# Kernel optimization log

Measured on AMD Instinct MI355X. Metric: run time of the kernel, lower is better.

The kernel has to match this reference:

```python
"""One layer of a hybrid streaming-encoder trunk (Hymba-style parallel head groups).

Inputs:  x (BATCH, SEQ, D_MODEL) float32, mem (BATCH, MEM_TOKENS, D_MODEL) float32, plus weights.
Output:  (BATCH, SEQ, D_MODEL) float32.

Layer = three sandwich-normalised residual sub-layers:
  1. token mixing: RMSNorm -> one combined input projection whose columns are split into
     an S5 diagonal-SSM channel-group branch (32 groups x 16 ch, 64-dim complex state each)
     and a forgetting-attention (FoX) head group (8 heads x 64) -> per-branch RMSNorm ->
     concatenation -> one output projection -> RMSNorm -> residual add
  2. cross-attention (4 heads) into 256 memory tokens -> RMSNorm -> residual add
  3. SwiGLU FFN -> RMSNorm -> residual add
All frame mixers are causal at frame level (hence also chunk-causal for CHUNK = 64).
"""
import math
import jax, jax.numpy as jnp
from jax import lax

D_MODEL = 1024
BATCH = 8
SEQ = 4096
DEPTH = 1

MEM_TOKENS = 256

SSM_WIDTH = D_MODEL // 2
SSM_GROUP_CH = 16
SSM_GROUPS = SSM_WIDTH // SSM_GROUP_CH
SSM_STATE = 64
FOX_WIDTH = D_MODEL - SSM_WIDTH
FOX_HEAD_DIM = 64
FOX_HEADS = FOX_WIDTH // FOX_HEAD_DIM
Q_BLOCK = 128
IN_PROJ_COLS = SSM_WIDTH + 3 * FOX_WIDTH + FOX_HEADS

XA_HEADS = 4
XA_HEAD_DIM = D_MODEL // XA_HEADS

FFN_HIDDEN = int(math.ceil(8 * D_MODEL / 3 / 256) * 256)

RMS_EPS = 1e-6
NEG_INF = -1e30
DT_MIN = 1e-3
DT_MAX = 1e-1


def rms_norm(x, g):
    xf = x.astype(jnp.float32)
    y = xf * lax.rsqrt(jnp.mean(xf * xf, axis=-1, keepdims=True) + RMS_EPS)
    return (y * g.astype(jnp.float32)).astype(x.dtype)


def s5_mixer(u, a_re, a_im, log_dt, b_re, b_im, c_re, c_im, d_skip, glu_w, glu_b):
    """S5 diagonal SSM per channel group. u: (B, S, SSM_WIDTH) -> (B, S, SSM_WIDTH)."""
    bsz, seq, _ = u.shape
    uf = u.astype(jnp.float32).reshape(bsz, seq, SSM_GROUPS, SSM_GROUP_CH)
    a = lax.complex(a_re.astype(jnp.float32), a_im.astype(jnp.float32))
    dt = jnp.exp(log_dt.astype(jnp.float32))[:, None]
    a_bar = jnp.exp(a * dt)
    b = lax.complex(b_re.astype(jnp.float32), b_im.astype(jnp.float32))
    b_bar = ((a_bar - 1.0) / a)[..., None] * b
    bu = jnp.einsum('bsgi,gni->bsgn', uf.astype(jnp.complex64), b_bar)
    a_seq = jnp.broadcast_to(a_bar, bu.shape)

    def combine(left, right):
        a_l, x_l = left
        a_r, x_r = right
        return a_l * a_r, a_r * x_l + x_r

    _, states = lax.associative_scan(combine, (a_seq, bu), axis=1)
    c = lax.complex(c_re.astype(jnp.float32), c_im.astype(jnp.float32))
    y = jnp.real(jnp.einsum('bsgn,gin->bsgi', states, c))
    y = y + d_skip.astype(jnp.float32).reshape(SSM_GROUPS, SSM_GROUP_CH) * uf
    y = y.reshape(bsz, seq, SSM_WIDTH)
    g = jax.nn.gelu(y)
    out = g * jax.nn.sigmoid(g @ glu_w.astype(jnp.float32) + glu_b.astype(jnp.float32))
    return out.astype(u.dtype)


def forgetting_attention(q, k, v, f_logit):
    """FoX attention. q,k,v: (B, S, H, Dh); f_logit: (B, S, H). Frame-causal."""
    bsz, seq, heads, hd = q.shape
    scale = 1.0 / math.sqrt(hd)
    cum_log_f = jnp.cumsum(jax.nn.log_sigmoid(f_logit.astype(jnp.float32)), axis=1)
    cum_log_f = jnp.transpose(cum_log_f, (0, 2, 1))
    outs = []
    for blk in range(seq // Q_BLOCK):
        q0 = blk * Q_BLOCK
        k_end = q0 + Q_BLOCK
        qb = q[:, q0:k_end]
        kb = k[:, :k_end]
        vb = v[:, :k_end]
        s = jnp.einsum('bqhd,bkhd->bhqk', qb, kb).astype(jnp.float32) * scale
        bias = cum_log_f[:, :, q0:k_end, None] - cum_log_f[:, :, None, :k_end]
        q_pos = q0 + jnp.arange(Q_BLOCK)
        k_pos = jnp.arange(k_end)
        mask = q_pos[:, None] >= k_pos[None, :]
        s = jnp.where(mask, s + bias, NEG_INF)
        p = jax.nn.softmax(s, axis=-1)
        outs.append(jnp.einsum('bhqk,bkhd->bqhd', p.astype(v.dtype), vb))
    return jnp.concatenate(outs, axis=1)


def memory_cross_attention(h, mem_n, wq, wkv, wo):
    bsz, seq, _ = h.shape
    m = mem_n.shape[1]
    q = (h @ wq).reshape(bsz, seq, XA_HEADS, XA_HEAD_DIM)
    kv = mem_n @ wkv
    k = kv[..., :D_MODEL].reshape(bsz, m, XA_HEADS, XA_HEAD_DIM)
    v = kv[..., D_MODEL:].reshape(bsz, m, XA_HEADS, XA_HEAD_DIM)
    s = jnp.einsum('bqhd,bmhd->bhqm', q, k).astype(jnp.float32) / math.sqrt(XA_HEAD_DIM)
    p = jax.nn.softmax(s, axis=-1)
    o = jnp.einsum('bhqm,bmhd->bqhd', p.astype(v.dtype), v).reshape(bsz, seq, D_MODEL)
    return o @ wo


def swiglu(h, w_gate, w_up, w_down):
    return (jax.nn.silu(h @ w_gate) * (h @ w_up)) @ w_down


def setup_inputs(seed: int = 0) -> dict:
    key = jax.random.key(seed)
    ks = jax.random.split(key, 40)
    f32 = jnp.float32

    def dense(k, fan_in, shape):
        return jax.random.normal(k, shape, f32) * fan_in ** -0.5

    def gain(k, n):
        return jnp.ones((n,), f32) + 0.02 * jax.random.normal(k, (n,), f32)

    n_idx = jnp.arange(SSM_STATE, dtype=f32)
    a_re = -0.5 + 0.01 * jax.random.normal(ks[4], (SSM_GROUPS, SSM_STATE), f32)
    a_im = math.pi * n_idx[None, :] + 0.01 * jax.random.normal(ks[5], (SSM_GROUPS, SSM_STATE), f32)
    log_dt = jax.random.uniform(ks[6], (SSM_GROUPS,), f32, math.log(DT_MIN), math.log(DT_MAX))
    b_scale = (2.0 * SSM_GROUP_CH) ** -0.5
    c_scale = (2.0 * SSM_STATE) ** -0.5
    return {
        "x": jax.random.normal(ks[0], (BATCH, SEQ, D_MODEL), f32),
        "mem": jax.random.normal(ks[1], (BATCH, MEM_TOKENS, D_MODEL), f32),
        "mix_pre_g": gain(ks[2], D_MODEL),
        "w_in": dense(ks[3], D_MODEL, (D_MODEL, IN_PROJ_COLS)),
        "ssm_a_re": a_re,
        "ssm_a_im": a_im,
        "ssm_log_dt": log_dt,
        "ssm_b_re": jax.random.normal(ks[7], (SSM_GROUPS, SSM_STATE, SSM_GROUP_CH), f32) * b_scale,
        "ssm_b_im": jax.random.normal(ks[8], (SSM_GROUPS, SSM_STATE, SSM_GROUP_CH), f32) * b_scale,
        "ssm_c_re": jax.random.normal(ks[9], (SSM_GROUPS, SSM_GROUP_CH, SSM_STATE), f32) * c_scale,
        "ssm_c_im": jax.random.normal(ks[10], (SSM_GROUPS, SSM_GROUP_CH, SSM_STATE), f32) * c_scale,
        "ssm_d": jax.random.normal(ks[11], (SSM_WIDTH,), f32),
        "ssm_glu_w": dense(ks[12], SSM_WIDTH, (SSM_WIDTH, SSM_WIDTH)),
        "ssm_glu_b": 0.01 * jax.random.normal(ks[13], (SSM_WIDTH,), f32),
        "fox_f_bias": jax.random.uniform(ks[14], (FOX_HEADS,), f32, 1.0, 4.0),
        "ssm_out_g": gain(ks[15], SSM_WIDTH),
        "fox_out_g": gain(ks[16], FOX_WIDTH),
        "w_out": dense(ks[17], D_MODEL, (D_MODEL, D_MODEL)),
        "mix_post_g": gain(ks[18], D_MODEL),
        "xa_pre_g": gain(ks[19], D_MODEL),
        "mem_g": gain(ks[20], D_MODEL),
        "xa_wq": dense(ks[21], D_MODEL, (D_MODEL, D_MODEL)),
        "xa_wkv": dense(ks[22], D_MODEL, (D_MODEL, 2 * D_MODEL)),
        "xa_wo": dense(ks[23], D_MODEL, (D_MODEL, D_MODEL)),
        "xa_post_g": gain(ks[24], D_MODEL),
        "ffn_pre_g": gain(ks[25], D_MODEL),
        "w_gate": dense(ks[26], D_MODEL, (D_MODEL, FFN_HIDDEN)),
        "w_up": dense(ks[27], D_MODEL, (D_MODEL, FFN_HIDDEN)),
        "w_down": dense(ks[28], FFN_HIDDEN, (FFN_HIDDEN, D_MODEL)),
        "ffn_post_g": gain(ks[29], D_MODEL),
    }


def reference(x, mem, mix_pre_g, w_in, ssm_a_re, ssm_a_im, ssm_log_dt, ssm_b_re, ssm_b_im,
              ssm_c_re, ssm_c_im, ssm_d, ssm_glu_w, ssm_glu_b, fox_f_bias, ssm_out_g, fox_out_g,
              w_out, mix_post_g, xa_pre_g, mem_g, xa_wq, xa_wkv, xa_wo, xa_post_g,
              ffn_pre_g, w_gate, w_up, w_down, ffn_post_g):
    bsz, seq, _ = x.shape
    mem_n = rms_norm(mem, mem_g)
    for _layer in range(DEPTH):
        h = rms_norm(x, mix_pre_g)
        proj = h @ w_in
        o0 = SSM_WIDTH
        u = proj[..., :o0]
        q = proj[..., o0:o0 + FOX_WIDTH].reshape(bsz, seq, FOX_HEADS, FOX_HEAD_DIM)
        k = proj[..., o0 + FOX_WIDTH:o0 + 2 * FOX_WIDTH].reshape(bsz, seq, FOX_HEADS, FOX_HEAD_DIM)
        v = proj[..., o0 + 2 * FOX_WIDTH:o0 + 3 * FOX_WIDTH].reshape(bsz, seq, FOX_HEADS, FOX_HEAD_DIM)
        f_logit = proj[..., o0 + 3 * FOX_WIDTH:] + fox_f_bias

        y_ssm = s5_mixer(u, ssm_a_re, ssm_a_im, ssm_log_dt, ssm_b_re, ssm_b_im,
                         ssm_c_re, ssm_c_im, ssm_d, ssm_glu_w, ssm_glu_b)
        y_fox = forgetting_attention(q, k, v, f_logit).reshape(bsz, seq, FOX_WIDTH)
        y_mix = jnp.concatenate([rms_norm(y_ssm, ssm_out_g), rms_norm(y_fox, fox_out_g)], axis=-1)
        x = x + rms_norm(y_mix @ w_out, mix_post_g)

        h = rms_norm(x, xa_pre_g)
        x = x + rms_norm(memory_cross_attention(h, mem_n, xa_wq, xa_wkv, xa_wo), xa_post_g)

        h = rms_norm(x, ffn_pre_g)
        x = x + rms_norm(swiglu(h, w_gate, w_up, w_down), ffn_post_g)
    return x
```

## Files before the change

kernel.hip:

```cpp
#include <hip/hip_runtime.h>
#include <hip/hip_cooperative_groups.h>
#include <hip/hip_bf16.h>
#include <cstdio>
#include <cstdint>
#include <cmath>
namespace cg = cooperative_groups;

#ifndef MK_COOP
#define MK_COOP 1
#endif

#define LAS __attribute__((address_space(3)))
#define GAS __attribute__((address_space(1)))

namespace pg8 {
typedef unsigned short bf16_t;
typedef short bf16x8 __attribute__((ext_vector_type(8)));
typedef float f32x4 __attribute__((ext_vector_type(4)));
typedef float f32x2 __attribute__((ext_vector_type(2)));
typedef unsigned u32x4 __attribute__((ext_vector_type(4)));
typedef unsigned u32x2 __attribute__((ext_vector_type(2)));
constexpr int BM = 256, BK = 64, HALF = 128, HTB = HALF * BK * 2, STAGE_BYTES = 8 * HTB, NXCD = 8, WGM = 8;

__host__ __device__ __forceinline__ int lds_byte(int r, int c) { const int st = (r >> 4) * 2 + (c >> 5), rr = r & 15, cc = c & 31, ob = rr * 64 + cc * 2; return st * 1024 + (ob ^ (((ob >> 9) & 1) << 5)); }
__host__ __device__ __forceinline__ void stage_rc(int b, int& R, int& C) { const int st = b / 1024, sb = b % 1024, swz = sb ^ (((sb >> 9) & 1) << 5); R = (st >> 1) * 16 + swz / 64; C = (st & 1) * 32 + (swz % 64) / 2; }
__host__ __device__ __forceinline__ int perm32(int rho) { const int n = rho >> 4, i = rho & 15; return 8 * (i >> 2) + 4 * n + (i & 3); }

struct Unit { int pm, pn, z; const char* a; const char* b; };
struct Gemm { int lda, ldb, K; };

__device__ __forceinline__ unsigned cvt_pk_bf16(float lo, float hi) { unsigned r; asm volatile("v_cvt_pk_bf16_f32 %0, %1, %2" : "=v"(r) : "v"(lo), "v"(hi)); return r; }
__device__ __forceinline__ void store8(bf16_t* p, f32x4 v0, f32x4 v1) { u32x4 w; w.x = cvt_pk_bf16(v0[0], v0[1]); w.y = cvt_pk_bf16(v0[2], v0[3]); w.z = cvt_pk_bf16(v1[0], v1[1]); w.w = cvt_pk_bf16(v1[2], v1[3]); *(u32x4*)p = w; }
__device__ __forceinline__ float bf_lo(unsigned w) { return __uint_as_float(w << 16); }
__device__ __forceinline__ float bf_hi(unsigned w) { return __uint_as_float(w & 0xffff0000u); }
__device__ __forceinline__ float fsigmoid(float z) { return __builtin_amdgcn_rcpf(1.0f + __builtin_amdgcn_exp2f(-1.4426950408889634f * z)); }
__device__ __forceinline__ float gelu_tanh(float y) { const float z2 = 1.5957691216057308f * (y + 0.044715f * y * y * y); return y * fsigmoid(z2); }

enum { MODE_MN = 0, MODE_SSM = 1, MODE_XS = 2, MODE_XPV = 3 };
template <int MODE> struct Sched {
    int nunits, G, c, nM, nN; const char* A; const char* B; size_t a_tile, b_tile;
    __device__ __forceinline__ bool next(int i, Unit& u) const {
        const long L = (long)i * G + c; if (L >= nunits) return false;
        if (MODE == MODE_MN) {
            int wgid = (int)L; const int nwg = nunits; { const int q = nwg / NXCD, r = nwg % NXCD, xcd = wgid % NXCD, off = wgid / NXCD; wgid = (xcd < r ? xcd * (q + 1) : r * (q + 1) + (xcd - r) * q) + off; }
            const int nig = WGM * nN, gid = wgid / nig, fm = gid * WGM, gsz = (nM - fm) < WGM ? (nM - fm) : WGM;
            u.pm = fm + ((wgid % nig) % gsz); u.pn = (wgid % nig) / gsz; u.z = 0;
            u.a = A + (size_t)u.pm * a_tile; u.b = B + (size_t)u.pn * b_tile;
        } else if (MODE == MODE_SSM) {
            const int g = (int)L >> 3, b = (int)L & 7; u.pm = b; u.pn = 0; u.z = g;
            u.a = A + (size_t)(g * 2048 + b * 256) * 384 * 2; u.b = B + (size_t)g * b_tile;
        } else if (MODE == MODE_XS) {
            const int h = (int)L & 3, pm = (int)L >> 2; u.pm = pm; u.pn = h; u.z = 0;
            u.a = A + ((size_t)pm * 256 * 1024 + h * 256) * 2; u.b = B + ((size_t)(pm >> 4) * 256 * 1024 + h * 256) * 2;
        } else {
            const int h = (int)L & 3, pm = (int)L >> 2; u.pm = pm; u.pn = h; u.z = 0;
            u.a = A + ((size_t)pm * 256 * 1024 + h * 256) * 2; u.b = B + ((size_t)h * 256 * 2048 + (pm >> 4) * 256) * 2;
        }
        return true;
    }
};

struct EpiPlain {
    bf16_t* O; int ldc;
    __device__ __forceinline__ void operator()(f32x4 (&acc)[2][2][4][2], const Unit& u, int wr, int wc, int fr, int fq, LAS unsigned char*) const {
        const int row0 = u.pm * BM + wr * 64 + fr, col0 = u.pn * BM + wc * 32 + 8 * fq;
#pragma unroll
        for (int ai = 0; ai < 2; ++ai)
#pragma unroll
            for (int m = 0; m < 4; ++m) { bf16_t* rowp = O + (size_t)(row0 + ai * HALF + m * 16) * ldc + col0;
#pragma unroll
                for (int bj = 0; bj < 2; ++bj) store8(rowp + bj * HALF, acc[ai][bj][m][0], acc[ai][bj][m][1]); }
    }
};
struct EpiInProj {
    bf16_t* UA; bf16_t* QKV; float qscale;
    __device__ __forceinline__ void operator()(f32x4 (&acc)[2][2][4][2], const Unit& u, int wr, int wc, int fr, int fq, LAS unsigned char*) const {
        const int colt = u.pn * BM + wc * 32 + 8 * fq;
        const float sc = (u.pn >= 2 && u.pn < 4) ? qscale : 1.0f;
#pragma unroll
        for (int ai = 0; ai < 2; ++ai)
#pragma unroll
            for (int m = 0; m < 4; ++m) { const int rowg = u.pm * BM + ai * HALF + wr * 64 + m * 16 + fr;
#pragma unroll
                for (int bj = 0; bj < 2; ++bj) { const int colg = colt + bj * HALF; bf16_t* dst;
                    if (u.pn < 2) { const int g = colg >> 4, c = colg & 15, b = rowg >> 12, t = rowg & 4095; dst = UA + ((size_t)(g * 2048 + b * 256 + (t >> 4)) * 384 + (t & 15) * 16 + c); }
                    else dst = QKV + (size_t)rowg * 1536 + (colg - 512);
                    store8(dst, acc[ai][bj][m][0] * sc, acc[ai][bj][m][1] * sc); } }
    }
};
struct EpiS1 {
    float* S;
    __device__ __forceinline__ void operator()(f32x4 (&acc)[2][2][4][2], const Unit& u, int wr, int wc, int fr, int fq, LAS unsigned char*) const {
        const int col = wc * 32 + 8 * fq;
// ... 350 lines not shown
    KRD(GL,0); GAPB(o[0]=__builtin_amdgcn_mfma_f32_32x32x16_bf16(PAF(1),VFR(1),o[0],0,0,0), C0,8); \
    KRD(GL,1); GAPB(o[1]=__builtin_amdgcn_mfma_f32_32x32x16_bf16(PAF(1),VFR(5),o[1],0,0,0), C0,12); \
    KRD(GL,2); GAPB(o[0]=__builtin_amdgcn_mfma_f32_32x32x16_bf16(PAF(2),VFR(2),o[0],0,0,0), C1,0); \
    KRD(GL,3); GAPB(o[1]=__builtin_amdgcn_mfma_f32_32x32x16_bf16(PAF(2),VFR(6),o[1],0,0,0), C1,4); \
    GAPB(o[0]=__builtin_amdgcn_mfma_f32_32x32x16_bf16(PAF(3),VFR(3),o[0],0,0,0), C1,8); \
    GAPB(o[1]=__builtin_amdgcn_mfma_f32_32x32x16_bf16(PAF(3),VFR(7),o[1],0,0,0), C1,12); \
    }while(0)
  int t=1;
  #undef CMASK
  #define CMASK(P0,P1,t) do{}while(0)
  for(;t+5<NT;t+=2){
    STEP(pB0,pB1,pA0,pA1,t,true,true,true);     WAIT_BAR(2); RESC(); ROT();
    STEP(pA0,pA1,pB0,pB1,t+1,true,true,true);   WAIT_BAR(2); RESC(); ROT();
  }
  #undef CMASK
  #define CMASK(P0,P1,t) do{int jb_=(t)-(NT-4); if(jb_>=0)cmask(P0,P1,jb_,qrel,hi);}while(0)
  #define ENDW(tt) do{ if((tt)+3<NT){WAIT_BAR(2);} else if((tt)+2<NT){WAIT_BAR(1);} else {WAIT_BAR(0);} }while(0)
  for(;t+1<NT;t+=2){
    STEP(pB0,pB1,pA0,pA1,t,(t+3<NT),(t+1<NT),(t+1<NT));       ENDW(t);   RESC(); ROT();
    STEP(pA0,pA1,pB0,pB1,t+1,(t+4<NT),(t+2<NT),(t+2<NT));     ENDW(t+1); RESC(); ROT();
  }
  STEP(pB0,pB1,pA0,pA1,NT-1,false,false,false); RESC();
  { float sacc=pB0[0]+pB0[1]; _Pragma("unroll") for(int r=2;r<16;++r)sacc+=pB0[r]; _Pragma("unroll") for(int r=0;r<16;++r)sacc+=pB1[r]; l_reg+=sacc;
    pw0=(u32x4){PKW(pB0,0),PKW(pB0,2),PKW(pB0,4),PKW(pB0,6)};pw1=(u32x4){PKW(pB0,8),PKW(pB0,10),PKW(pB0,12),PKW(pB0,14)};pw2=(u32x4){PKW(pB1,0),PKW(pB1,2),PKW(pB1,4),PKW(pB1,6)};pw3=(u32x4){PKW(pB1,8),PKW(pB1,10),PKW(pB1,12),PKW(pB1,14)};
    int ln_=lane; asm volatile("":"+v"(ln_)); const int vb0=(int)(lds0+LDS_V)+((ln_>>4)&1)*32+(ln_&3)*8+(4*(ln_>>5)+((ln_&15)>>2))*64;
    SBAR(); pv(o,vb0+sl_cur,PAF(0),PAF(1),PAF(2),PAF(3)); }
  #undef PKW
  #undef PAF
  #undef VFR
  #undef PIN
  #undef MX3
  #undef GAPA
  #undef GAPB
  #undef EX
  #undef VRD
  #undef KRD
  #undef STEP
  #undef ENDW
  {auto rr=__builtin_amdgcn_permlane32_swap(__float_as_uint(l_reg),__float_as_uint(l_reg),false,false);l_reg=__uint_as_float(rr[0])+__uint_as_float(rr[1]);}
  if(hi==0)wsf[32+r32]=l_reg;asm volatile("s_waitcnt lgkmcnt(0)":::"memory");
  float rli[16];
  #pragma unroll
  for(int r=0;r<16;++r)rli[r]=__builtin_amdgcn_rcpf(wsf[32+crow(r,hi)]);
  bf16*Ow=O+(rowbase+q0+wid*QBLK)*OP+h*D;
  { bf16*stg=(bf16*)(shm+LDS_OST)+wid*2048;
    #pragma unroll
    for(int r=0;r<16;++r){const int orow=crow(r,hi);
      #pragma unroll
      for(int d0=0;d0<2;++d0)stg[orow*64+d0*32+r32]=__float2bfloat16(o[d0][r]*rli[r]);}
    asm volatile("s_waitcnt lgkmcnt(0)":::"memory");
    #pragma unroll
    for(int i=0;i<4;++i){const int row=i*8+(lane>>3),ch=lane&7; const u32x4 v=*(const u32x4*)(stg+row*64+ch*8); ATTN_STORE16(Ow+(long)row*OP+ch*8,v);} }
  asm volatile("s_waitcnt lgkmcnt(0)\n\ts_barrier":::"memory");
  #undef DMA_K
  #undef DMA_V
  #undef CMASK
  #undef KBIAS
  #undef START
  #undef RESC
  #undef ROT
}
constexpr int ATTN_LDS_BYTES=LDS_BYTES;
#undef SBAR
#undef WAIT_BAR
}

constexpr int NWAVES = 8, NTHR = NWAVES * 64;
constexpr int BATCH = 8, SEQ = 4096, D = 1024, M = BATCH * SEQ;
constexpr int NGRP = 32, NST = 64, SSMW = 512, FOXH = 8;
constexpr int FF = 2816, MEMT = 256, MROWS = BATCH * MEMT;
constexpr int WIN_LD = 2056;
constexpr float RMS_EPS = 1e-6f;
constexpr float LOG2E = 1.4426950408889634f;

constexpr size_t MiB = 1u << 20;
constexpr size_t WS_LOGF = 2 * MiB, WS_FCUM = 3 * MiB;
constexpr size_t WS_WIN = 4 * MiB, WS_WGLU = 8 * MiB, WS_WOUT = 9 * MiB, WS_WQ = 11 * MiB, WS_WKV = 13 * MiB, WS_WO = 17 * MiB, WS_WGU = 19 * MiB, WS_WDN = 30 * MiB;
constexpr size_t WS_W1S = 36 * MiB, WS_W3S = 40 * MiB, WS_MEMN = 46 * MiB, WS_KMEM = 50 * MiB, WS_VT = 54 * MiB;
constexpr size_t WS_H = 64 * MiB, WS_T = 128 * MiB, WS_YMIX = 192 * MiB, WS_QKV = 256 * MiB, WS_UA = 352 * MiB, WS_S = 400 * MiB, WS_G = 432 * MiB, WS_END = 464 * MiB;
constexpr size_t WS_Q2 = WS_YMIX, WS_P = WS_QKV, WS_O2 = WS_UA, WS_ACT = WS_QKV;
static_assert(WS_WGU + (size_t)2 * FF * D * 2 <= WS_WDN && WS_WDN + (size_t)D * FF * 2 <= WS_W1S && WS_W3S + (size_t)NGRP * 256 * 384 * 2 <= WS_MEMN, "ws map");
static_assert(WS_UA + (size_t)NGRP * 2048 * 384 * 2 <= WS_S && WS_S + (size_t)NGRP * 2048 * 128 * 4 <= WS_G && WS_ACT + (size_t)M * FF * 2 <= WS_G + 32 * MiB, "ws map");

constexpr int RING_BYTES = 131072, SCR_OFF = RING_BYTES, LDS_BYTES = 147456;
static_assert(attn_body::ATTN_LDS_BYTES <= RING_BYTES, "attention LDS");

typedef unsigned short bf16;
typedef unsigned v4u __attribute__((ext_vector_type(4)));
typedef float f32x4 __attribute__((ext_vector_type(4)));
#define LDS_WAIT() asm volatile("s_waitcnt lgkmcnt(0)" ::: "memory")
__device__ __forceinline__ unsigned f2bf(float f) { unsigned u = __builtin_bit_cast(unsigned, f); return (u + 0x7fffu + ((u >> 16) & 1u)) >> 16; }
__device__ __forceinline__ unsigned pk2(float lo, float hi) { return f2bf(lo) | (f2bf(hi) << 16); }
__device__ __forceinline__ float wave_sum(float v) {
#pragma unroll
    for (int o = 1; o < 64; o <<= 1) v += __shfl_xor(v, o);
    return v;
}

__device__ __forceinline__ int fresh_tid() { int t = threadIdx.x; asm volatile("" : "+v"(t)); return t; }
struct Args { const float* in[30]; float* out; unsigned char* ws; int ph_lo, ph_hi; };
typedef const __attribute__((address_space(4))) Args* KArgs;
struct Frame {
    LAS unsigned char* lds;
    int wave, vcu, G;
    KArgs kap; float* out; unsigned char* ws;
    __device__ __forceinline__ const float* inp(int i) const { KArgs p = kap; asm volatile("" : "+s"(p)); return p->in[i]; }
};

__device__ __forceinline__ void transpose_item(const float* W, int ldw, int col0, int k0, bf16* WT, int Kp, int drow, LAS float* scr, int lane) {
#pragma unroll 8
    for (int i = 0; i < 32; ++i) { const int kk = 2 * i + (lane >> 5); scr[kk * 33 + (lane & 31)] = W[(size_t)(k0 + kk) * ldw + col0 + (lane & 31)]; }
    LDS_WAIT(); asm volatile("" ::: "memory");
    const int c = lane & 7;
#pragma unroll
    for (int j = 0; j < 4; ++j) { const int n = (lane >> 3) + 8 * j; const LAS float* s = scr + (8 * c) * 33 + n;
        v4u o; o.x = pk2(s[0 * 33], s[1 * 33]); o.y = pk2(s[2 * 33], s[3 * 33]); o.z = pk2(s[4 * 33], s[5 * 33]); o.w = pk2(s[6 * 33], s[7 * 33]);
        *(v4u*)(WT + (size_t)(drow + n) * Kp + k0 + 8 * c) = o; }
    LDS_WAIT(); asm volatile("" ::: "memory");
}
__device__ __forceinline__ void cpow(float are, float aim, float dt, float tau, float& pr, float& pi) {
    const float mag = __builtin_amdgcn_exp2f(are * dt * tau * LOG2E);
    float rev = aim * dt * tau * 0.15915494309189535f; rev -= __builtin_rintf(rev);
    pr = mag * __builtin_amdgcn_cosf(rev); pi = mag * __builtin_amdgcn_sinf(rev);
}
__device__ __forceinline__ void zoh_coef(float are, float aim, float dt, float& cr, float& ci) {
    float br, bi; cpow(are, aim, dt, 1.0f, br, bi); const float nr = br - 1.0f, ni = bi, den = 1.0f / (are * are + aim * aim);
    cr = (nr * are + ni * aim) * den; ci = (ni * are - nr * aim) * den;
}
__device__ __forceinline__ void store16bf(bf16* dst, const float (&v)[16]) {
    v4u a, b; a.x = pk2(v[0], v[1]); a.y = pk2(v[2], v[3]); a.z = pk2(v[4], v[5]); a.w = pk2(v[6], v[7]); b.x = pk2(v[8], v[9]); b.y = pk2(v[10], v[11]); b.z = pk2(v[12], v[13]); b.w = pk2(v[14], v[15]);
    *(v4u*)dst = a; *(v4u*)(dst + 8) = b;
}
__device__ __forceinline__ void p0_ssm_tables(Frame& F) {
    const float* a_re = F.inp(4); const float* a_im = F.inp(5); const float* log_dt = F.inp(6); const float* b_re = F.inp(7); const float* b_im = F.inp(8);
    const float* c_re = F.inp(9); const float* c_im = F.inp(10); const float* dsk = F.inp(11);
    bf16* W1S = (bf16*)(F.ws + WS_W1S); bf16* W3S = (bf16*)(F.ws + WS_W3S);
    const int gt = F.vcu * NTHR + fresh_tid(), NT_ = F.G * NTHR;
    constexpr int NA = NGRP * 16 * 16 * 16, NB = NGRP * 16 * 16 * 64, NC = NGRP * 64 * 16;
    for (int it = gt; it < NA + NB + NC; it += NT_) {
        if (it < NA) {
            const int i = it & 15, o = (it >> 4) & 15, j = (it >> 8) & 15, g = it >> 12;
            float acc[16];
#pragma unroll
            for (int c = 0; c < 16; ++c) acc[c] = 0.f;
            if (i <= j) {
                const float dt = __expf(log_dt[g]), tau = (float)(j - i);
                for (int n = 0; n < NST; ++n) {
                    const float are = a_re[g * NST + n], aim = a_im[g * NST + n];
                    float pr, pi, cr, ci; cpow(are, aim, dt, tau, pr, pi); zoh_coef(are, aim, dt, cr, ci);
                    const float wr_ = pr * cr - pi * ci, wi_ = pr * ci + pi * cr;
                    const float Cr = c_re[(g * 16 + o) * NST + n], Ci = c_im[(g * 16 + o) * NST + n];
                    const float qr = Cr * wr_ - Ci * wi_, qi = Cr * wi_ + Ci * wr_;
                    const f32x4* br = (const f32x4*)(b_re + (size_t)(g * NST + n) * 16); const f32x4* bi = (const f32x4*)(b_im + (size_t)(g * NST + n) * 16);
#pragma unroll
                    for (int c4 = 0; c4 < 4; ++c4) { const f32x4 x = br[c4], y = bi[c4];
#pragma unroll
                        for (int e = 0; e < 4; ++e) acc[4 * c4 + e] += qr * x[e] - qi * y[e]; }
                }
                if (i == j) { const float dv = dsk[g * 16 + o];
#pragma unroll
                    for (int c = 0; c < 16; ++c) acc[c] += (c == o) ? dv : 0.f; }
            }
            store16bf(W3S + ((size_t)(g * 256 + j * 16 + o) * 384 + i * 16), acc);
        } else if (it < NA + NB) {
            const int r = it - NA, n = r & 63, o = (r >> 6) & 15, j = (r >> 10) & 15, g = r >> 14;
            const float dt = __expf(log_dt[g]); float pr, pi; cpow(a_re[g * NST + n], a_im[g * NST + n], dt, (float)(j + 1), pr, pi);
            const float Cr = c_re[(g * 16 + o) * NST + n], Ci = c_im[(g * 16 + o) * NST + n];
            bf16* row = W3S + (size_t)(g * 256 + j * 16 + o) * 384;
            row[256 + n] = (bf16)f2bf(Cr * pr - Ci * pi); row[320 + n] = (bf16)f2bf(-(Cr * pi + Ci * pr));
        } else {
            const int r = it - NA - NB, i = r & 15, n = (r >> 4) & 63, g = r >> 10;
            const float dt = __expf(log_dt[g]), are = a_re[g * NST + n], aim = a_im[g * NST + n];
            float pr, pi, cr, ci; cpow(are, aim, dt, (float)(15 - i), pr, pi); zoh_coef(are, aim, dt, cr, ci);
            const float wr_ = pr * cr - pi * ci, wi_ = pr * ci + pi * cr;
            float vr[16], vi[16];
            const f32x4* br = (const f32x4*)(b_re + (size_t)(g * NST + n) * 16); const f32x4* bi = (const f32x4*)(b_im + (size_t)(g * NST + n) * 16);
#pragma unroll
            for (int c4 = 0; c4 < 4; ++c4) { const f32x4 x = br[c4], y = bi[c4];
#pragma unroll
                for (int e = 0; e < 4; ++e) { vr[4 * c4 + e] = wr_ * x[e] - wi_ * y[e]; vi[4 * c4 + e] = wr_ * y[e] + wi_ * x[e]; } }
            store16bf(W1S + ((size_t)(g * 256 + n) * 256 + i * 16), vr);
// ... 62 lines not shown
__device__ __forceinline__ void cumsum_phase(Frame& F) {
    const int tid_ = fresh_tid(), lane_ = tid_ & 63;
    LAS float* wtot = (LAS float*)(F.lds + SCR_OFF);
    const float* LOGF = (const float*)(F.ws + WS_LOGF); float* FCUM = (float*)(F.ws + WS_FCUM);
    for (int seq = F.vcu; seq < BATCH * FOXH; seq += F.G) {
        const f32x4* src = (const f32x4*)(LOGF + (size_t)seq * SEQ + 8 * tid_); f32x4 a = src[0], b = src[1];
        a[1] += a[0]; a[2] += a[1]; a[3] += a[2]; b[0] += a[3]; b[1] += b[0]; b[2] += b[1]; b[3] += b[2];
        float inc = b[3];
#pragma unroll
        for (int o = 1; o < 64; o <<= 1) { const float nb = __shfl_up(inc, o); if (lane_ >= o) inc += nb; }
        if (lane_ == 63) wtot[F.wave] = inc;
        __syncthreads();
        float base = inc - b[3];
        for (int w = 0; w < F.wave; ++w) base += wtot[w];
        f32x4* dst = (f32x4*)(FCUM + (size_t)seq * SEQ + 8 * tid_);
        dst[0] = (a + base) * LOG2E; dst[1] = (b + base) * LOG2E;
        __syncthreads();
    }
}
__device__ __forceinline__ void ssm_scan_item(Frame& F, int g, int b) {
    const int n = fresh_tid() & 63;
    const float dt = __expf(F.inp(6)[g]); float Ar, Ai; cpow(F.inp(4)[g * NST + n], F.inp(5)[g * NST + n], dt, 16.0f, Ar, Ai);
    const float* S = (const float*)(F.ws + WS_S) + (size_t)(g * 2048 + b * 256) * 128; bf16* UA = (bf16*)(F.ws + WS_UA) + (size_t)(g * 2048 + b * 256) * 384;
    float hr = 0.f, hi = 0.f;
#pragma unroll 8
    for (int k = 0; k < 256; ++k) {
        const float sr = S[k * 128 + n], si = S[k * 128 + 64 + n];
        UA[k * 384 + 256 + n] = (bf16)f2bf(hr); UA[k * 384 + 320 + n] = (bf16)f2bf(hi);
        const float nr = Ar * hr - Ai * hi + sr, ni = Ar * hi + Ai * hr + si; hr = nr; hi = ni;
    }
}
__device__ __forceinline__ void rowpass_mix(Frame& F) {
    const int lane_ = fresh_tid() & 63;
    const int gw = F.vcu * NWAVES + F.wave, NGW = F.G * NWAVES; const float* g1 = F.inp(15); const float* g2 = F.inp(16);
    for (int m = gw; m < M; m += NGW) {
        v4u* row = (v4u*)((bf16*)(F.ws + WS_YMIX) + (size_t)m * D);
#pragma unroll
        for (int hf = 0; hf < 2; ++hf) { const v4u w = row[hf * 64 + lane_]; float x[8];
            x[0] = pg8::bf_lo(w.x); x[1] = pg8::bf_hi(w.x); x[2] = pg8::bf_lo(w.y); x[3] = pg8::bf_hi(w.y); x[4] = pg8::bf_lo(w.z); x[5] = pg8::bf_hi(w.z); x[6] = pg8::bf_lo(w.w); x[7] = pg8::bf_hi(w.w);
            float s = 0.f;
#pragma unroll
            for (int e = 0; e < 8; ++e) s += x[e] * x[e];
            const float rstd = 1.0f / sqrtf(wave_sum(s) * (1.f / 512.f) + RMS_EPS);
            const float* gp = (hf ? g2 : g1) + 8 * lane_; const f32x4 ga = *(const f32x4*)gp, gb = *(const f32x4*)(gp + 4);
            v4u o; o.x = pk2(x[0] * rstd * ga[0], x[1] * rstd * ga[1]); o.y = pk2(x[2] * rstd * ga[2], x[3] * rstd * ga[3]); o.z = pk2(x[4] * rstd * gb[0], x[5] * rstd * gb[1]); o.w = pk2(x[6] * rstd * gb[2], x[7] * rstd * gb[3]);
            row[hf * 64 + lane_] = o; }
    }
}
__device__ __forceinline__ void rowpass_res(Frame& F, const float* xin, float* xo, const float* gpost, const float* gpre) {
    const int lane_ = fresh_tid() & 63;
    const int gw = F.vcu * NWAVES + F.wave, NGW = F.G * NWAVES;
    for (int m = gw; m < M; m += NGW) {
        const unsigned long long* tr = (const unsigned long long*)((const bf16*)(F.ws + WS_T) + (size_t)m * D) + lane_;
        const f32x4* xr = (const f32x4*)(xin + (size_t)m * D) + lane_;
        f32x4 t[4], x[4]; float s = 0.f;
#pragma unroll
        for (int j = 0; j < 4; ++j) { const unsigned long long w = tr[64 * j]; x[j] = xr[64 * j];
            t[j] = (f32x4){pg8::bf_lo((unsigned)w), pg8::bf_hi((unsigned)w), pg8::bf_lo((unsigned)(w >> 32)), pg8::bf_hi((unsigned)(w >> 32))};
            s += (t[j].x * t[j].x + t[j].y * t[j].y) + (t[j].z * t[j].z + t[j].w * t[j].w); }
        const float rstd = 1.0f / sqrtf(wave_sum(s) * (1.f / D) + RMS_EPS); float s2 = 0.f;
        f32x4* orow = (f32x4*)(xo + (size_t)m * D) + lane_;
#pragma unroll
        for (int j = 0; j < 4; ++j) { const f32x4 gv = ((const f32x4*)gpost)[64 * j + lane_]; x[j] = x[j] + t[j] * rstd * gv; orow[64 * j] = x[j];
            s2 += (x[j].x * x[j].x + x[j].y * x[j].y) + (x[j].z * x[j].z + x[j].w * x[j].w); }
        if (gpre) { const float r2 = 1.0f / sqrtf(wave_sum(s2) * (1.f / D) + RMS_EPS);
            unsigned long long* o8 = (unsigned long long*)((bf16*)(F.ws + WS_H) + (size_t)m * D) + lane_;
#pragma unroll
            for (int j = 0; j < 4; ++j) { const f32x4 gv = ((const f32x4*)gpre)[64 * j + lane_]; const f32x4 hv = x[j] * r2 * gv;
                o8[64 * j] = (unsigned long long)pk2(hv.x, hv.y) | ((unsigned long long)pk2(hv.z, hv.w) << 32); } }
    }
}

constexpr int N_PHASES = 16;
__global__ void __launch_bounds__(NTHR, 2) mk_fwd(Args args) {
    __builtin_assume(__builtin_amdgcn_workitem_id_y() == 0); __builtin_assume(__builtin_amdgcn_workitem_id_z() == 0);
    extern __shared__ __attribute__((aligned(16))) unsigned char lds[];
    Frame F;
    F.lds = (LAS unsigned char*)lds;
    F.wave = __builtin_amdgcn_readfirstlane((int)threadIdx.x >> 6);
    F.G = gridDim.x; { const int bx = blockIdx.x; F.vcu = (F.G % 8 == 0) ? (bx % 8) * (F.G / 8) + bx / 8 : bx; }
    F.kap = (KArgs)__builtin_amdgcn_kernarg_segment_ptr();
    F.out = args.out; F.ws = args.ws;
    LAS unsigned char* ring = F.lds; LAS unsigned char* scr = F.lds + SCR_OFF;
    const int lo = args.ph_lo, hi = args.ph_hi, bx = (int)blockIdx.x, G = F.G;
#ifndef ONLY_PHASE
#define ONLY_PHASE -1
#endif
#define IN(k) ((ONLY_PHASE < 0 || ONLY_PHASE == (k)) && lo <= (k) && (k) < hi)
#define SEAM(k) do { if (IN(k) && IN((k) + 1)) cg::this_grid().sync(); } while (0)
    using namespace pg8;
    const char* wsc = (const char*)F.ws;

    if (IN(0)) { p0_prologue(F); } SEAM(0);

    if (IN(1)) {
        Gemm g{1024, 1024, 1024}; Sched<MODE_MN> S{128 * 8, G, bx, 128, 8, wsc + WS_H, wsc + WS_WIN, (size_t)256 * 1024 * 2, (size_t)256 * 1024 * 2};
        EpiInProj E{(bf16_t*)(F.ws + WS_UA), (bf16_t*)(F.ws + WS_QKV), attn_body::C2};
        gemm_phase<EpiInProj, Sched<MODE_MN>, true>(ring, g, S, E, scr);
    } SEAM(1);

    if (IN(2)) {
        cumsum_phase(F);
        { Gemm g{384, 256, 256}; Sched<MODE_SSM> S{256, G, bx, 0, 0, wsc + WS_UA, wsc + WS_W1S, 0, (size_t)256 * 256 * 2};
          EpiS1 E{(float*)(F.ws + WS_S)}; gemm_phase<EpiS1, Sched<MODE_SSM>, true>(ring, g, S, E, scr); }
        { Gemm g{1024, 1024, 1024}; Sched<MODE_MN> S{8 * 4, G, bx, 8, 4, wsc + WS_MEMN, wsc + WS_WKV, (size_t)256 * 1024 * 2, (size_t)256 * 1024 * 2};
          EpiPlain E{(bf16_t*)(F.ws + WS_KMEM), 1024}; gemm_phase<EpiPlain, Sched<MODE_MN>, true>(ring, g, S, E, scr); }
        { Gemm g{1024, 1024, 1024}; Sched<MODE_MN> S{4 * 8, G, (bx + G - 32) % G, 4, 8, wsc + WS_WKV + (size_t)1024 * 1024 * 2, wsc + WS_MEMN, (size_t)256 * 1024 * 2, (size_t)256 * 1024 * 2};
          EpiPlain E{(bf16_t*)(F.ws + WS_VT), 2048}; gemm_phase<EpiPlain, Sched<MODE_MN>, true>(ring, g, S, E, scr); }
    } SEAM(2);

    if (IN(3)) {
        const attn_body::bf16* QKV = (const attn_body::bf16*)(F.ws + WS_QKV);
        for (int quad = F.vcu; quad < 256; quad += G) {
            const int bh = quad >> 2, s = quad & 3;
#pragma unroll 1
            for (int i = 0; i < 4; ++i) { const int qb = (i == 0) ? s : (i == 1) ? 7 - s : (i == 2) ? 8 + s : 15 - s;
                attn_body::attn_unit<8>(bh >> 3, bh & 7, qb, QKV, QKV + 512, QKV + 1024, (attn_body::bf16*)(F.ws + WS_YMIX) + 512, (const float*)(F.ws + WS_FCUM), (char*)lds); }
        }
    }

    if (IN(4)) {
        __syncthreads();
        if (F.wave == 0) for (int L = bx; L < 256; L += G) ssm_scan_item(F, L >> 3, L & 7);
        __threadfence(); __syncthreads();
        Gemm g{384, 384, 384}; Sched<MODE_SSM> S{256, G, bx, 0, 0, wsc + WS_UA, wsc + WS_W3S, 0, (size_t)256 * 384 * 2};
        EpiS3 E{(bf16_t*)(F.ws + WS_G)}; gemm_phase<EpiS3, Sched<MODE_SSM>, true>(ring, g, S, E, scr);
    } SEAM(4);

    if (IN(5)) {
        Gemm g{512, 512, 512}; Sched<MODE_MN> S{128 * 2, G, bx, 128, 2, wsc + WS_G, wsc + WS_WGLU, (size_t)256 * 512 * 2, (size_t)256 * 512 * 2};
        EpiGlu E{(const bf16_t*)(F.ws + WS_G), F.inp(13), (bf16_t*)(F.ws + WS_YMIX)}; gemm_phase<EpiGlu, Sched<MODE_MN>, true>(ring, g, S, E, scr);
    } SEAM(5);

    if (IN(6)) { rowpass_mix(F); } SEAM(6);

    if (IN(7)) {
        Gemm g{1024, 1024, 1024}; Sched<MODE_MN> S{128 * 4, G, bx, 128, 4, wsc + WS_YMIX, wsc + WS_WOUT, (size_t)256 * 1024 * 2, (size_t)256 * 1024 * 2};
        EpiPlain E{(bf16_t*)(F.ws + WS_T), 1024}; gemm_phase<EpiPlain, Sched<MODE_MN>, true>(ring, g, S, E, scr);
    } SEAM(7);

    if (IN(8)) { rowpass_res(F, F.inp(0), F.out, F.inp(18), F.inp(19)); } SEAM(8);

    if (IN(9)) {
        Gemm g{1024, 1024, 1024}; Sched<MODE_MN> S{128 * 4, G, bx, 128, 4, wsc + WS_H, wsc + WS_WQ, (size_t)256 * 1024 * 2, (size_t)256 * 1024 * 2};
        EpiPlain E{(bf16_t*)(F.ws + WS_Q2), 1024}; gemm_phase<EpiPlain, Sched<MODE_MN>, true>(ring, g, S, E, scr);
    } SEAM(9);

    if (IN(10)) {
        Gemm g{1024, 1024, 256}; Sched<MODE_XS> S{128 * 4, G, bx, 0, 0, wsc + WS_Q2, wsc + WS_KMEM, 0, 0};
        EpiSoftmax E{(bf16_t*)(F.ws + WS_P), 1024, 0.0625f * LOG2E}; gemm_phase<EpiSoftmax, Sched<MODE_XS>, true>(ring, g, S, E, scr);
    } SEAM(10);

    if (IN(11)) {
        Gemm g{1024, 2048, 256}; Sched<MODE_XPV> S{128 * 4, G, bx, 0, 0, wsc + WS_P, wsc + WS_VT, 0, 0};
        EpiPlain E{(bf16_t*)(F.ws + WS_O2), 1024}; gemm_phase<EpiPlain, Sched<MODE_XPV>, true>(ring, g, S, E, scr);
    } SEAM(11);

    if (IN(12)) {
        Gemm g{1024, 1024, 1024}; Sched<MODE_MN> S{128 * 4, G, bx, 128, 4, wsc + WS_O2, wsc + WS_WO, (size_t)256 * 1024 * 2, (size_t)256 * 1024 * 2};
        EpiPlain E{(bf16_t*)(F.ws + WS_T), 1024}; gemm_phase<EpiPlain, Sched<MODE_MN>, true>(ring, g, S, E, scr);
    } SEAM(12);

    if (IN(13)) { rowpass_res(F, F.out, F.out, F.inp(24), F.inp(25)); } SEAM(13);

    if (IN(14)) {
        Gemm g{1024, 1024, 1024}; Sched<MODE_MN> S{128 * 22, G, bx, 128, 22, wsc + WS_H, wsc + WS_WGU, (size_t)256 * 1024 * 2, (size_t)256 * 1024 * 2};
        EpiSwiglu E{(bf16_t*)(F.ws + WS_ACT), FF}; gemm_phase<EpiSwiglu, Sched<MODE_MN>, true>(ring, g, S, E, scr);
    } SEAM(14);

    if (IN(15)) {
        Gemm g{FF, FF, FF}; Sched<MODE_MN> S{128 * 4, G, bx, 128, 4, wsc + WS_ACT, wsc + WS_WDN, (size_t)256 * FF * 2, (size_t)256 * FF * 2};
        EpiPlain E{(bf16_t*)(F.ws + WS_T), 1024}; gemm_phase<EpiPlain, Sched<MODE_MN>, true>(ring, g, S, E, scr);
    } SEAM(15);
    if (IN(16)) { rowpass_res(F, F.out, F.out, F.inp(29), nullptr); }
#undef IN
#undef SEAM
}

extern "C" void kernel_launch(void* const* d_in, const int* in_sizes, int n_in, void* d_out, int out_size, void* d_ws, size_t ws_size, hipStream_t stream) {
    static int grid = 0;
    if (grid == 0) {
        if (n_in != 30 || in_sizes[0] != M * D || out_size != M * D || ws_size < WS_END) { fprintf(stderr, "kernel_launch: unexpected shapes (n_in %d, in0 %d, out %d, ws %zu)\n", n_in, n_in > 0 ? in_sizes[0] : -1, out_size, ws_size); grid = -1; return; }
        int dev = 0, cus = 0, per_cu = 0;
        if (hipGetDevice(&dev) != hipSuccess || hipDeviceGetAttribute(&cus, hipDeviceAttributeMultiprocessorCount, dev) != hipSuccess) { grid = -1; return; }
        if (hipFuncSetAttribute((const void*)mk_fwd, hipFuncAttributeMaxDynamicSharedMemorySize, LDS_BYTES) != hipSuccess) { fprintf(stderr, "kernel_launch: hipFuncSetAttribute failed\n"); grid = -1; return; }
        if (hipOccupancyMaxActiveBlocksPerMultiprocessor(&per_cu, (const void*)mk_fwd, NTHR, LDS_BYTES) != hipSuccess || per_cu < 1) { fprintf(stderr, "kernel_launch: occupancy query says %d\n", per_cu); per_cu = 1; }
        (void)hipGetLastError();
        grid = cus;
    }
    if (grid < 0) return;
    Args a{};
    for (int i = 0; i < 30; ++i) a.in[i] = (const float*)d_in[i];
    a.out = (float*)d_out; a.ws = (unsigned char*)d_ws;
#if MK_COOP
    a.ph_lo = 0; a.ph_hi = N_PHASES + 1;
    void* kargs[] = {&a};
    const hipError_t le = hipLaunchCooperativeKernel((const void*)mk_fwd, dim3(grid), dim3(NTHR), kargs, LDS_BYTES, stream);
    if (le != hipSuccess) fprintf(stderr, "kernel_launch: cooperative launch failed: %s (grid %d)\n", hipGetErrorName(le), grid);
#else
    const int cuts[] = {0, 1, 2, 3, 5, 6, 7, 8, 9, 10, 11, 12, 13, 14, 15, 16, 17};
    for (int li = 0; li + 1 < (int)(sizeof(cuts) / sizeof(int)); ++li) {
        a.ph_lo = cuts[li]; a.ph_hi = cuts[li + 1];
        hipLaunchKernelGGL(mk_fwd, dim3(grid), dim3(NTHR), LDS_BYTES, stream, a);
    }
#endif
}
```

Before: 1.984 ms.

## Replace cooperative grid sync with hierarchical per-XCD atomic barrier

Replaces cg::this_grid().sync() at phase seams with a custom two-level barrier: blocks first arrive on a per-XCD counter, and the last arriver of each XCD joins a top-level counter before releasing its XCD. The aim is to cut grid-wide barrier latency by reducing contention on one global atomic. It adds a memset of the control words before each launch and a spin-with-timeout fallback. It also adds DUP_SEAM/DUP_PHASE probe macros that, at their default values, leave each barrier and phase running once.

```diff
diff --git a/kernel.hip b/kernel.hip
--- a/kernel.hip
+++ b/kernel.hip
@@ -9,6 +9,8 @@
 #ifndef MK_COOP
 #define MK_COOP 1
 #endif
+#define DUP_SEAM 1
+#define DUP_PHASE -1
 
 #define LAS __attribute__((address_space(3)))
 #define GAS __attribute__((address_space(1)))
@@ -525,7 +527,8 @@
 static_assert(WS_WGU + (size_t)2 * FF * D * 2 <= WS_WDN && WS_WDN + (size_t)D * FF * 2 <= WS_W1S && WS_W3S + (size_t)NGRP * 256 * 384 * 2 <= WS_MEMN, "ws map");
 static_assert(WS_UA + (size_t)NGRP * 2048 * 384 * 2 <= WS_S && WS_S + (size_t)NGRP * 2048 * 128 * 4 <= WS_G && WS_ACT + (size_t)M * FF * 2 <= WS_G + 32 * MiB, "ws map");
 
-constexpr int RING_BYTES = 131072, SCR_OFF = RING_BYTES, LDS_BYTES = 147456;
+constexpr int RING_BYTES = 131072, SCR_OFF = RING_BYTES, MISC_OFF = SCR_OFF + 8192, LDS_BYTES = 147456;
+constexpr size_t WS_CTL = 0, CTL_ZERO_BYTES = 65536;
 static_assert(attn_body::ATTN_LDS_BYTES <= RING_BYTES, "attention LDS");
 
 typedef unsigned short bf16;
@@ -540,6 +543,67 @@
     return v;
 }
 
+
+#define XB_TMO      128
+#define XB_XCNT(j)  (256  + 64 * (j))
+#define XB_XSUB(j)  (1280 + 64 * (j))
+#define XB_XGEN(j)  (2304 + 64 * (j))
+#define XB_TOP      3328
+#define XB_TOPGEN   3392
+#define XCD_BAR_WORDS 3456
+#define XB_SPIN_CAP (1u << 18)
+__device__ __forceinline__ unsigned xb_ld(unsigned* p)              { return __hip_atomic_load(p, __ATOMIC_RELAXED, __HIP_MEMORY_SCOPE_AGENT); }
+__device__ __forceinline__ unsigned xb_add(unsigned* p, unsigned v) { return __hip_atomic_fetch_add(p, v, __ATOMIC_RELAXED, __HIP_MEMORY_SCOPE_AGENT); }
+__device__ __forceinline__ unsigned xb_xcc_id() { return (unsigned)__builtin_amdgcn_s_getreg((3 << 11) | 20) & 0xFu; }
+#define XB_SPIN(cond, bar) do { unsigned _sp = 0; while (cond) { __builtin_amdgcn_s_sleep(1); \
+    if ((++_sp & 255u) == 0u) { if (xb_ld(&(bar)[XB_TMO])) break; if (_sp > XB_SPIN_CAP) { atomicAdd(&(bar)[XB_TMO], 1u); break; } } } } while (0)
+struct XcdBarrier { unsigned* bar; unsigned x; volatile LAS unsigned* st; };
+__device__ __forceinline__ XcdBarrier xcd_barrier_post(unsigned* bar, volatile LAS unsigned* st) {
+    XcdBarrier b; b.bar = bar; b.x = xb_xcc_id(); b.st = st;
+    if (threadIdx.x == 0) (void)xb_add(&bar[XB_XCNT(b.x)], 1u);
+    return b;
+}
+__device__ __forceinline__ void xcd_barrier_complete(unsigned* bar, unsigned x, unsigned& nloc, unsigned& nx) {
+    const unsigned G = gridDim.x * gridDim.y * gridDim.z;
+    unsigned sum, cnt, mine, sp = 0u;
+    for (;;) {
+        sum = 0u; cnt = 0u; mine = 0u;
+#pragma unroll
+        for (unsigned j = 0; j < 16; ++j) { const unsigned c = xb_ld(&bar[XB_XCNT(j)]); sum += c; cnt += (c > 0u) ? 1u : 0u; mine = (j == x) ? c : mine; }
+        if (sum == G) break;
+        __builtin_amdgcn_s_sleep(1);
+        if ((++sp & 255u) == 0u) { if (xb_ld(&bar[XB_TMO])) break; if (sp > XB_SPIN_CAP) { atomicAdd(&bar[XB_TMO], 1u); break; } }
+    }
+    nloc = mine > 0u ? mine : 1u; nx = cnt > 0u ? cnt : 1u;
+}
+__device__ __forceinline__ void xcd_barrier(const XcdBarrier& b) {
+    asm volatile("s_waitcnt vmcnt(0)" ::: "memory");
+    __syncthreads();
+    if (threadIdx.x == 0) {
+        unsigned* bar = b.bar;
+        __builtin_amdgcn_s_waitcnt(0);
+        unsigned nloc = b.st[0], nx = b.st[1];
+        if (nloc == 0u) { xcd_barrier_complete(bar, b.x, nloc, nx); b.st[0] = nloc; b.st[1] = nx; }
+        const unsigned old = xb_add(&bar[XB_XSUB(b.x)], 1u);
+        const unsigned gen = old / nloc;
+        if (old + 1u == (gen + 1u) * nloc) {
+            __builtin_amdgcn_fence(__ATOMIC_RELEASE, "agent");
+            asm volatile("s_waitcnt vmcnt(0)" ::: "memory");
+            const unsigned og = xb_add(&bar[XB_TOP], 1u);
+            const unsigned tg = og / nx;
+            if (og + 1u == (tg + 1u) * nx) xb_add(&bar[XB_TOPGEN], 1u);
+            else XB_SPIN(xb_ld(&bar[XB_TOPGEN]) == tg, bar);
+            __builtin_amdgcn_fence(__ATOMIC_ACQUIRE, "agent");
+            xb_add(&bar[XB_XGEN(b.x)], 1u);
+            asm volatile("s_waitcnt vmcnt(0)" ::: "memory");
+        } else {
+            XB_SPIN(xb_ld(&bar[XB_XGEN(b.x)]) == gen, bar);
+            __builtin_amdgcn_fence(__ATOMIC_ACQUIRE, "agent");
+            asm volatile("s_waitcnt vmcnt(0)" ::: "memory");
+        }
+    }
+    __syncthreads();
+}
 __device__ __forceinline__ int fresh_tid() { int t = threadIdx.x; asm volatile("" : "+v"(t)); return t; }
 struct Args { const float* in[30]; float* out; unsigned char* ws; int ph_lo, ph_hi; };
 typedef const __attribute__((address_space(4))) Args* KArgs;
@@ -768,24 +832,30 @@
     F.kap = (KArgs)__builtin_amdgcn_kernarg_segment_ptr();
     F.out = args.out; F.ws = args.ws;
     LAS unsigned char* ring = F.lds; LAS unsigned char* scr = F.lds + SCR_OFF;
+    volatile LAS unsigned* MISC = (volatile LAS unsigned*)(F.lds + MISC_OFF);
+    if (threadIdx.x < 32) MISC[threadIdx.x] = 0u;
+    __syncthreads();
+    XcdBarrier bar = xcd_barrier_post((unsigned*)(args.ws + WS_CTL), MISC + 8);
+    if (args.ph_lo < 0) cg::this_grid().sync();
     const int lo = args.ph_lo, hi = args.ph_hi, bx = (int)blockIdx.x, G = F.G;
 #ifndef ONLY_PHASE
 #define ONLY_PHASE -1
 #endif
 #define IN(k) ((ONLY_PHASE < 0 || ONLY_PHASE == (k)) && lo <= (k) && (k) < hi)
-#define SEAM(k) do { if (IN(k) && IN((k) + 1)) cg::this_grid().sync(); } while (0)
+#define SEAM(k) do { if (IN(k) && IN((k) + 1)) for (int s_ = 0; s_ < DUP_SEAM; ++s_) xcd_barrier(bar); } while (0)
+#define REP(k) for (int rep_ = 0; rep_ < ((DUP_PHASE == (k)) ? 2 : 1); ++rep_)
     using namespace pg8;
     const char* wsc = (const char*)F.ws;
 
-    if (IN(0)) { p0_prologue(F); } SEAM(0);
-
-    if (IN(1)) {
+    if (IN(0)) REP(0) { p0_prologue(F); } SEAM(0);
+
+    if (IN(1)) REP(1) {
         Gemm g{1024, 1024, 1024}; Sched<MODE_MN> S{128 * 8, G, bx, 128, 8, wsc + WS_H, wsc + WS_WIN, (size_t)256 * 1024 * 2, (size_t)256 * 1024 * 2};
         EpiInProj E{(bf16_t*)(F.ws + WS_UA), (bf16_t*)(F.ws + WS_QKV), attn_body::C2};
         gemm_phase<EpiInProj, Sched<MODE_MN>, true>(ring, g, S, E, scr);
     } SEAM(1);
 
-    if (IN(2)) {
+    if (IN(2)) REP(2) {
         cumsum_phase(F);
         { Gemm g{384, 256, 256}; Sched<MODE_SSM> S{256, G, bx, 0, 0, wsc + WS_UA, wsc + WS_W1S, 0, (size_t)256 * 256 * 2};
           EpiS1 E{(float*)(F.ws + WS_S)}; gemm_phase<EpiS1, Sched<MODE_SSM>, true>(ring, g, S, E, scr); }
@@ -795,7 +865,7 @@
           EpiPlain E{(bf16_t*)(F.ws + WS_VT), 2048}; gemm_phase<EpiPlain, Sched<MODE_MN>, true>(ring, g, S, E, scr); }
     } SEAM(2);
 
-    if (IN(3)) {
+    if (IN(3)) REP(3) {
         const attn_body::bf16* QKV = (const attn_body::bf16*)(F.ws + WS_QKV);
         for (int quad = F.vcu; quad < 256; quad += G) {
             const int bh = quad >> 2, s = quad & 3;
@@ -805,7 +875,7 @@
         }
     }
 
-    if (IN(4)) {
+    if (IN(4)) REP(4) {
         __syncthreads();
         if (F.wave == 0) for (int L = bx; L < 256; L += G) ssm_scan_item(F, L >> 3, L & 7);
         __threadfence(); __syncthreads();
@@ -813,52 +883,52 @@
         EpiS3 E{(bf16_t*)(F.ws + WS_G)}; gemm_phase<EpiS3, Sched<MODE_SSM>, true>(ring, g, S, E, scr);
     } SEAM(4);
 
-    if (IN(5)) {
+    if (IN(5)) REP(5) {
         Gemm g{512, 512, 512}; Sched<MODE_MN> S{128 * 2, G, bx, 128, 2, wsc + WS_G, wsc + WS_WGLU, (size_t)256 * 512 * 2, (size_t)256 * 512 * 2};
         EpiGlu E{(const bf16_t*)(F.ws + WS_G), F.inp(13), (bf16_t*)(F.ws + WS_YMIX)}; gemm_phase<EpiGlu, Sched<MODE_MN>, true>(ring, g, S, E, scr);
     } SEAM(5);
 
-    if (IN(6)) { rowpass_mix(F); } SEAM(6);
-
-    if (IN(7)) {
+    if (IN(6)) REP(6) { rowpass_mix(F); } SEAM(6);
+
+    if (IN(7)) REP(7) {
         Gemm g{1024, 1024, 1024}; Sched<MODE_MN> S{128 * 4, G, bx, 128, 4, wsc + WS_YMIX, wsc + WS_WOUT, (size_t)256 * 1024 * 2, (size_t)256 * 1024 * 2};
         EpiPlain E{(bf16_t*)(F.ws + WS_T), 1024}; gemm_phase<EpiPlain, Sched<MODE_MN>, true>(ring, g, S, E, scr);
     } SEAM(7);
 
-    if (IN(8)) { rowpass_res(F, F.inp(0), F.out, F.inp(18), F.inp(19)); } SEAM(8);
-
-    if (IN(9)) {
+    if (IN(8)) REP(8) { rowpass_res(F, F.inp(0), F.out, F.inp(18), F.inp(19)); } SEAM(8);
+
+    if (IN(9)) REP(9) {
         Gemm g{1024, 1024, 1024}; Sched<MODE_MN> S{128 * 4, G, bx, 128, 4, wsc + WS_H, wsc + WS_WQ, (size_t)256 * 1024 * 2, (size_t)256 * 1024 * 2};
         EpiPlain E{(bf16_t*)(F.ws + WS_Q2), 1024}; gemm_phase<EpiPlain, Sched<MODE_MN>, true>(ring, g, S, E, scr);
     } SEAM(9);
 
-    if (IN(10)) {
+    if (IN(10)) REP(10) {
         Gemm g{1024, 1024, 256}; Sched<MODE_XS> S{128 * 4, G, bx, 0, 0, wsc + WS_Q2, wsc + WS_KMEM, 0, 0};
         EpiSoftmax E{(bf16_t*)(F.ws + WS_P), 1024, 0.0625f * LOG2E}; gemm_phase<EpiSoftmax, Sched<MODE_XS>, true>(ring, g, S, E, scr);
     } SEAM(10);
 
-    if (IN(11)) {
+    if (IN(11)) REP(11) {
         Gemm g{1024, 2048, 256}; Sched<MODE_XPV> S{128 * 4, G, bx, 0, 0, wsc + WS_P, wsc + WS_VT, 0, 0};
         EpiPlain E{(bf16_t*)(F.ws + WS_O2), 1024}; gemm_phase<EpiPlain, Sched<MODE_XPV>, true>(ring, g, S, E, scr);
     } SEAM(11);
 
-    if (IN(12)) {
+    if (IN(12)) REP(12) {
         Gemm g{1024, 1024, 1024}; Sched<MODE_MN> S{128 * 4, G, bx, 128, 4, wsc + WS_O2, wsc + WS_WO, (size_t)256 * 1024 * 2, (size_t)256 * 1024 * 2};
         EpiPlain E{(bf16_t*)(F.ws + WS_T), 1024}; gemm_phase<EpiPlain, Sched<MODE_MN>, true>(ring, g, S, E, scr);
     } SEAM(12);
 
-    if (IN(13)) { rowpass_res(F, F.out, F.out, F.inp(24), F.inp(25)); } SEAM(13);
-
-    if (IN(14)) {
+    if (IN(13)) REP(13) { rowpass_res(F, F.out, F.out, F.inp(24), F.inp(25)); } SEAM(13);
+
+    if (IN(14)) REP(14) {
         Gemm g{1024, 1024, 1024}; Sched<MODE_MN> S{128 * 22, G, bx, 128, 22, wsc + WS_H, wsc + WS_WGU, (size_t)256 * 1024 * 2, (size_t)256 * 1024 * 2};
         EpiSwiglu E{(bf16_t*)(F.ws + WS_ACT), FF}; gemm_phase<EpiSwiglu, Sched<MODE_MN>, true>(ring, g, S, E, scr);
     } SEAM(14);
 
-    if (IN(15)) {
+    if (IN(15)) REP(15) {
         Gemm g{FF, FF, FF}; Sched<MODE_MN> S{128 * 4, G, bx, 128, 4, wsc + WS_ACT, wsc + WS_WDN, (size_t)256 * FF * 2, (size_t)256 * FF * 2};
         EpiPlain E{(bf16_t*)(F.ws + WS_T), 1024}; gemm_phase<EpiPlain, Sched<MODE_MN>, true>(ring, g, S, E, scr);
     } SEAM(15);
-    if (IN(16)) { rowpass_res(F, F.out, F.out, F.inp(29), nullptr); }
+    if (IN(16)) REP(16) { rowpass_res(F, F.out, F.out, F.inp(29), nullptr); }
 #undef IN
 #undef SEAM
 }
@@ -875,6 +945,7 @@
         grid = cus;
     }
     if (grid < 0) return;
+    if (hipMemsetAsync((char*)d_ws + WS_CTL, 0, CTL_ZERO_BYTES, stream) != hipSuccess) { fprintf(stderr, "kernel_launch: memset of the barrier words failed\n"); return; }
     Args a{};
     for (int i = 0; i < 30; ++i) a.in[i] = (const float*)d_in[i];
     a.out = (float*)d_out; a.ws = (unsigned char*)d_ws;
```

New measurement: 1.636 ms. -17.5%, faster.
